# Optimization experiments

Hardware: AMD Instinct MI355X
Metric: run time of the kernel (lower is better)

The kernel has to match this reference:

```python
import math
import jax, jax.numpy as jnp
from jax import lax

D_MODEL = 2048
BATCH = 4
SEQ = 4096
DEPTH = 2

QBLOCK = 128
RMS_EPS = 1e-6
NEG_INF = -1e30
D_FF = 5632

MLA_HEADS = 4
MLA_Q_RANK = 512
MLA_KV_RANK = 256
MLA_NOPE = 128
MLA_ROPE = 64
MLA_V = 128
ROPE_THETA = 10000.0

DIFF_HEADS = 4
DIFF_QK = 64
DIFF_V = 128

NSA_HEADS = 4
NSA_D = 128
NSA_CMP_LEN = 32
NSA_CMP_STRIDE = 16
NSA_SEL_BLOCK = 64
NSA_N_SELECT = 16
NSA_WINDOW = 512
NSA_FORCE_BONUS = 1e4

SB_HEADS = 4
SB_D = 128

N_ALIBI_HEADS = DIFF_HEADS + NSA_HEADS
MIX_WIDTH = MLA_HEADS * MLA_V + DIFF_HEADS * DIFF_V + NSA_HEADS * NSA_D + SB_HEADS * SB_D

IN_SIZES = (
    MLA_Q_RANK, MLA_KV_RANK, MLA_ROPE,
    DIFF_HEADS * 2 * DIFF_QK, DIFF_HEADS * 2 * DIFF_QK, DIFF_HEADS * DIFF_V,
    NSA_HEADS * NSA_D, NSA_D, NSA_D, NSA_D, NSA_D, NSA_D, NSA_D, NSA_HEADS * 3,
    SB_HEADS * SB_D, SB_HEADS * SB_D, SB_HEADS * SB_D,
)
D_IN = sum(IN_SIZES)


def _in_offsets():
    offs, acc = [], 0
    for w in IN_SIZES[:-1]:
        acc += w
        offs.append(acc)
    return offs


def _rms(x, g):
    xf = x.astype(jnp.float32)
    y = xf * lax.rsqrt(jnp.mean(xf * xf, axis=-1, keepdims=True) + RMS_EPS)
    return (y * g.astype(jnp.float32)).astype(x.dtype)


def _swiglu(x, w_gate, w_up, w_down):
    return (jax.nn.silu(x @ w_gate) * (x @ w_up)) @ w_down


def _heads(x, h):
    b, s, c = x.shape
    return x.reshape(b, s, h, c // h).transpose(0, 2, 1, 3)


def _merge(x):
    b, h, s, d = x.shape
    return x.transpose(0, 2, 1, 3).reshape(b, s, h * d)


def _to_qblocks(x):
    b, h, s, d = x.shape
    return x.reshape(b, h, s // QBLOCK, QBLOCK, d).transpose(2, 0, 1, 3, 4)


def _from_qblocks(y):
    nb, b, h, qb, d = y.shape
    return y.transpose(1, 2, 0, 3, 4).reshape(b, h, nb * qb, d)


def _sweep(fn, *qs):
    nb = qs[0].shape[2] // QBLOCK
    out = lax.map(lambda a: fn(*a), (jnp.arange(nb), *[_to_qblocks(z) for z in qs]))
    return _from_qblocks(out)


def _masked_softmax(s, mask):
    s = jnp.where(mask, s.astype(jnp.float32), NEG_INF)
    m = jnp.max(s, axis=-1, keepdims=True)
    e = jnp.where(mask, jnp.exp(s - m), 0.0)
    return e / jnp.maximum(jnp.sum(e, axis=-1, keepdims=True), 1e-30)


def _rope(x, cos, sin):
    xf = x.astype(jnp.float32)
    x1, x2 = jnp.split(xf, 2, axis=-1)
    return jnp.concatenate([x1 * cos - x2 * sin, x2 * cos + x1 * sin], axis=-1).astype(x.dtype)


def _alibi_slopes(n):
    return 2.0 ** (-8.0 * jnp.arange(1, n + 1, dtype=jnp.float32) / n)


def _mla(c_q, c_kv, k_rope, cq_norm, ckv_norm, w_uq, w_ukv, qn_norm, qr_norm, kn_norm, kr_norm, o_norm, cos, sin):
    q = _heads(_rms(c_q, cq_norm) @ w_uq, MLA_HEADS)
    kv = _heads(_rms(c_kv, ckv_norm) @ w_ukv, MLA_HEADS)
    q_nope = _rms(q[..., :MLA_NOPE], qn_norm)
    q_rope = _rope(_rms(q[..., MLA_NOPE:], qr_norm), cos, sin)
    k_nope = _rms(kv[..., :MLA_NOPE], kn_norm)
    v = kv[..., MLA_NOPE:]
    k_r = _rope(_rms(k_rope, kr_norm), cos, sin)
    s = q.shape[2]
    kpos = jnp.arange(s)
    scale = (MLA_NOPE + MLA_ROPE) ** -0.5

    def block(i, qn, qr):
        t = i * QBLOCK + jnp.arange(QBLOCK)
        sc = (jnp.einsum('bhqd,bhkd->bhqk', qn, k_nope).astype(jnp.float32)
              + jnp.einsum('bhqr,bkr->bhqk', qr, k_r).astype(jnp.float32)) * scale
        p = _masked_softmax(sc, kpos[None, :] <= t[:, None])
        return jnp.einsum('bhqk,bhkd->bhqd', p.astype(v.dtype), v)

    o = _sweep(block, q_nope, q_rope)
    return _merge(_rms(o, o_norm))


def _diff(q, k, v, q_norm, k_norm, lq1, lk1, lq2, lk2, subln, slopes, lambda_init):
    b, s, _ = q.shape
    f32 = jnp.float32

    def split2(z):
        z = z.reshape(b, s, DIFF_HEADS, 2, DIFF_QK).transpose(3, 0, 2, 1, 4)
        return z[0], z[1]

    q1, q2 = split2(q)
    k1, k2 = split2(k)
    q1, q2 = _rms(q1, q_norm), _rms(q2, q_norm)
    k1, k2 = _rms(k1, k_norm), _rms(k2, k_norm)
    vh = _heads(v, DIFF_HEADS)
    lam = (jnp.exp(jnp.sum(lq1.astype(f32) * lk1.astype(f32)))
           - jnp.exp(jnp.sum(lq2.astype(f32) * lk2.astype(f32))) + lambda_init)
    kpos = jnp.arange(s)
    scale = DIFF_QK ** -0.5

    def block(i, q1b, q2b):
        t = i * QBLOCK + jnp.arange(QBLOCK)
        mask = kpos[None, :] <= t[:, None]
        bias = -slopes[:, None, None] * (t[:, None] - kpos[None, :]).astype(f32)
        s1 = jnp.einsum('bhqd,bhkd->bhqk', q1b, k1).astype(f32) * scale + bias
        s2 = jnp.einsum('bhqd,bhkd->bhqk', q2b, k2).astype(f32) * scale + bias
        p = _masked_softmax(s1, mask) - lam * _masked_softmax(s2, mask)
        return jnp.einsum('bhqk,bhkd->bhqd', p.astype(vh.dtype), vh)

    o = _sweep(block, q1, q2)
    return _merge(_rms(o, subln) * (1.0 - lambda_init))


def _nsa(q, kc_raw, vc_raw, ks, vs, kw, vw, gate_logits, q_norm, pe_k, w_ck, pe_v, w_cv,
         kc_norm, ks_norm, kw_norm, o_norm, slopes):
    b, s, _ = q.shape
    f32 = jnp.float32
    qh = _rms(_heads(q, NSA_HEADS), q_norm)
    gates = jax.nn.sigmoid(gate_logits.astype(f32)).reshape(b, s, NSA_HEADS, 3).transpose(0, 2, 1, 3)

    n_cmp = (s - NSA_CMP_LEN) // NSA_CMP_STRIDE + 1
    c_start = NSA_CMP_STRIDE * jnp.arange(n_cmp)
    tok = c_start[:, None] + jnp.arange(NSA_CMP_LEN)[None, :]
    c_end = c_start + NSA_CMP_LEN - 1

    def compress(z, pe, w):
        blocks = z[:, tok] + pe
        return blocks.reshape(b, n_cmp, NSA_CMP_LEN * NSA_D) @ w

    kc = _rms(compress(kc_raw, pe_k, w_ck), kc_norm)
    vc = compress(vc_raw, pe_v, w_cv)

    n_sb = s // NSA_SEL_BLOCK
    n_sel = min(NSA_N_SELECT, n_sb)
    ks_b = _rms(ks, ks_norm).reshape(b, n_sb, NSA_SEL_BLOCK, NSA_D)
    vs_b = vs.reshape(b, n_sb, NSA_SEL_BLOCK, NSA_D)
    sel_start = NSA_SEL_BLOCK * jnp.arange(n_sb)
    overlap = ((c_start[:, None] < sel_start[None, :] + NSA_SEL_BLOCK)
               & (c_start[:, None] + NSA_CMP_LEN > sel_start[None, :])).astype(f32)

    kw_p = jnp.pad(_rms(kw, kw_norm), ((0, 0), (NSA_WINDOW, 0), (0, 0)))
    vw_p = jnp.pad(vw, ((0, 0), (NSA_WINDOW, 0), (0, 0)))

    scale = NSA_D ** -0.5
    slope4 = slopes[None, :, None, None]
    jb = jnp.arange(n_sb)

    def block(i, qb, gb):
        t = i * QBLOCK + jnp.arange(QBLOCK)
        tf = t.astype(f32)
        sc = (jnp.einsum('bhqd,bnd->bhqn', qb, kc).astype(f32) * scale
              - slope4 * (tf[:, None] - c_end[None, :].astype(f32)))
        pc = _masked_softmax(sc, c_end[None, :] <= t[:, None])
        oc = jnp.einsum('bhqn,bnd->bhqd', pc.astype(vc.dtype), vc).astype(f32)
        imp = jnp.einsum('bhqn,nj->bqj', pc, overlap)
        cur = t // NSA_SEL_BLOCK
        valid = sel_start[None, :] <= t[:, None]
        forced = (jb[None, :] == 0) | (jb[None, :] == cur[:, None]) | (jb[None, :] == cur[:, None] - 1)
        score = jnp.where(valid, imp + jnp.where(forced, NSA_FORCE_BONUS, 0.0), NEG_INF)
        top_val, top_idx = lax.top_k(score, n_sel)
        picked = top_val > 0.5 * NEG_INF
        kg = jax.vmap(lambda kb_, ib_: kb_[ib_])(ks_b, top_idx)
        vg = jax.vmap(lambda vb_, ib_: vb_[ib_])(vs_b, top_idx)
        pos = top_idx[..., None] * NSA_SEL_BLOCK + jnp.arange(NSA_SEL_BLOCK)
        ms = picked[..., None] & (pos <= t[None, :, None, None])
        ss = (jnp.einsum('bhqd,bqnkd->bhqnk', qb, kg).astype(f32) * scale
              - slope4[..., None] * (tf[None, :, None, None] - pos.astype(f32))[:, None])
        m_tok = n_sel * NSA_SEL_BLOCK
        ps = _masked_softmax(ss.reshape(b, NSA_HEADS, QBLOCK, m_tok), ms.reshape(b, 1, QBLOCK, m_tok))
        osel = jnp.einsum('bhqm,bqmd->bhqd', ps.astype(vg.dtype), vg.reshape(b, QBLOCK, m_tok, NSA_D)).astype(f32)
        kwin = lax.dynamic_slice_in_dim(kw_p, i * QBLOCK, QBLOCK + NSA_WINDOW, axis=1)
        vwin = lax.dynamic_slice_in_dim(vw_p, i * QBLOCK, QBLOCK + NSA_WINDOW, axis=1)
        kp = i * QBLOCK - NSA_WINDOW + jnp.arange(QBLOCK + NSA_WINDOW)
        mw = (kp[None, :] <= t[:, None]) & (t[:, None] - kp[None, :] < NSA_WINDOW) & (kp[None, :] >= 0)
        sw = (jnp.einsum('bhqd,bkd->bhqk', qb, kwin).astype(f32) * scale
              - slope4 * (tf[:, None] - kp[None, :].astype(f32)))
        pw = _masked_softmax(sw, mw)
        ow = jnp.einsum('bhqk,bkd->bhqd', pw.astype(vwin.dtype), vwin).astype(f32)
        g = gb.astype(f32)
        o = g[..., 0:1] * oc + g[..., 1:2] * osel + g[..., 2:3] * ow
        return o.astype(qb.dtype)

    o = _sweep(block, qh, gates)
    return _merge(_rms(o, o_norm))


def _stick_breaking(q, k, v, o_norm):
    qh, kh, vh = _heads(q, SB_HEADS), _heads(k, SB_HEADS), _heads(v, SB_HEADS)
    s = qh.shape[2]
    kpos = jnp.arange(s)
    scale = SB_D ** -0.5

    def block(i, qb):
        t = i * QBLOCK + jnp.arange(QBLOCK)
        z = jnp.einsum('bhqd,bhkd->bhqk', qb, kh).astype(jnp.float32) * scale
        mask = kpos[None, :] < t[:, None]
        log_not = jnp.where(mask, jax.nn.log_sigmoid(-z), 0.0)
        after = lax.cumsum(log_not, axis=3, reverse=True) - log_not
        a = jnp.where(mask, jnp.exp(jax.nn.log_sigmoid(z) + after), 0.0)
        return jnp.einsum('bhqk,bhkd->bhqd', a.astype(vh.dtype), vh)

    o = _sweep(block, qh)
    return _merge(_rms(o, o_norm))


def setup_inputs(seed: int = 0) -> dict:
    key = jax.random.key(seed)
    keys = iter(jax.random.split(key, 64))
    L, D, F = DEPTH, D_MODEL, D_FF
    f32 = jnp.float32

    def dense(shape, fan_in):
        return jax.random.normal(next(keys), shape, f32) * fan_in ** -0.5

    def gain(shape):
        return 1.0 + 0.05 * jax.random.normal(next(keys), shape, f32)

    def small(shape, sc):
        return sc * jax.random.normal(next(keys), shape, f32)
# ... rest of the reference not shown
```

## Files before the change

kernel.hip:

```cpp
#include <hip/hip_runtime.h>
#include <hip/hip_cooperative_groups.h>
#include <cstdio>
#include <cstdint>
#include <cmath>
namespace cg = cooperative_groups;
namespace pg8 {
#define PG8_LAS __attribute__((address_space(3)))
typedef unsigned short bf16_t;
typedef short bf16x8 __attribute__((ext_vector_type(8)));
typedef float f32x4 __attribute__((ext_vector_type(4)));
typedef unsigned u32x4 __attribute__((ext_vector_type(4)));
constexpr int BM = 256, BK = 64, HALF = 128, HTB = HALF * BK * 2  , STAGE_BYTES = 8 * HTB, NXCD = 8, WGM = 8;

__host__ __device__ __forceinline__ int lds_byte(int r, int c) { const int st = (r >> 4) * 2 + (c >> 5), rr = r & 15, cc = c & 31, ob = rr * 64 + cc * 2; return st * 1024 + (ob ^ (((ob >> 9) & 1) << 5)); }
__host__ __device__ __forceinline__ void stage_rc(int b, int& R, int& C) { const int st = b / 1024, sb = b % 1024, swz = sb ^ (((sb >> 9) & 1) << 5); R = (st >> 1) * 16 + swz / 64; C = (st & 1) * 32 + (swz % 64) / 2; }
__host__ __device__ __forceinline__ int perm32(int rho) { const int n = rho >> 4, i = rho & 15; return 8 * (i >> 2) + 4 * n + (i & 3); }

struct Unit { int pm, pn; };
struct Gemm { const bf16_t* A; const bf16_t* Bt; int M, N, K, lda; };

struct StaticOrder {
    int nM, nN, nwg, G, c;
    __host__ __device__ void init(int M, int N, int G_, int c_) { nM = M / BM; nN = N / BM; nwg = nM * nN; G = G_; c = c_; }
    __host__ __device__ bool next(int i, Unit& u) const {
        const long L = (long)i * G + c; if (L >= nwg) return false;
        int wgid = (int)L; { const int q = nwg / NXCD, r = nwg % NXCD, xcd = wgid % NXCD, off = wgid / NXCD; wgid = (xcd < r ? xcd * (q + 1) : r * (q + 1) + (xcd - r) * q) + off; }
        const int nig = WGM * nN, gid = wgid / nig, fm = gid * WGM, gsz = (nM - fm) < WGM ? (nM - fm) : WGM;
        u.pm = fm + ((wgid % nig) % gsz); u.pn = (wgid % nig) / gsz; return true;
    }
    __device__ __forceinline__ void a_ready(const Unit&) const {}
    __device__ __forceinline__ void done(const Unit&) const {}
};

__device__ __forceinline__ unsigned cvt_pk_bf16(float lo, float hi) { unsigned r; asm volatile("v_cvt_pk_bf16_f32 %0, %1, %2" : "=v"(r) : "v"(lo), "v"(hi)); return r; }
typedef float f32x2 __attribute__((ext_vector_type(2)));
typedef unsigned u32x2 __attribute__((ext_vector_type(2)));
__device__ __forceinline__ float ssq_rstd(const float* P, int row, int fq) { float s = 0.f;
#pragma unroll
    for (int j = 0; j < 8; ++j) s += P[(size_t)(8 * fq + j) * 16384 + row];
    s += __shfl_xor(s, 16); s += __shfl_xor(s, 32); return 1.0f / sqrtf(s * (1.0f / 2048) + 1e-6f); }
struct EpiStoreBf16 {
    static constexpr bool PERM = true, AFTER_DRAIN = false;
    bf16_t* O; int ldc; int ncols; const float* ssq;
    __device__ __forceinline__ void operator()(const f32x4 (&acc)[2][2][4][2], const Unit& u, int wr, int wc, int fr, int fq) const {
        const int row0 = u.pm * BM + wr * 64 + fr; const int col0 = u.pn * BM + wc * 32 + 8 * fq;
#pragma unroll
        for (int ai = 0; ai < 2; ++ai)
#pragma unroll
            for (int m = 0; m < 4; ++m) { bf16_t* rowp = O + (size_t)(row0 + ai * HALF + m * 16) * ldc;
                const float rs = ssq ? ssq_rstd(ssq, row0 + ai * HALF + m * 16, fq) : 1.0f;
#pragma unroll
                for (int bj = 0; bj < 2; ++bj) { const int c = col0 + bj * HALF;
                    if (c < ncols) { const f32x4 v0 = acc[ai][bj][m][0] * rs, v1 = acc[ai][bj][m][1] * rs; u32x4 w;
                        w.x = cvt_pk_bf16(v0[0], v0[1]); w.y = cvt_pk_bf16(v0[2], v0[3]); w.z = cvt_pk_bf16(v1[0], v1[1]); w.w = cvt_pk_bf16(v1[2], v1[3]);
                        *(u32x4*)(rowp + c) = w; } } }
    }
};
struct EpiSwiGLU {
    static constexpr bool PERM = true, AFTER_DRAIN = false;
    bf16_t* H; int ldc; const float* ssq;
    __device__ __forceinline__ void operator()(const f32x4 (&acc)[2][2][4][2], const Unit& u, int wr, int wc, int fr, int fq) const {
        const int row0 = u.pm * BM + wr * 64 + fr; const int col0 = u.pn * HALF + wc * 32 + 8 * fq;
#pragma unroll
        for (int ai = 0; ai < 2; ++ai)
#pragma unroll
            for (int m = 0; m < 4; ++m) { bf16_t* rowp = H + (size_t)(row0 + ai * HALF + m * 16) * ldc + col0;
                float r[8]; const float rs = ssq ? ssq_rstd(ssq, row0 + ai * HALF + m * 16, fq) : 1.0f;
#pragma unroll
                for (int n = 0; n < 2; ++n)
#pragma unroll
                    for (int e = 0; e < 4; ++e) { const float g = acc[ai][0][m][n][e] * rs, up = acc[ai][1][m][n][e] * rs;
                        r[n * 4 + e] = g * up * __builtin_amdgcn_rcpf(1.0f + __expf(-g)); }
                u32x4 w; w.x = cvt_pk_bf16(r[0], r[1]); w.y = cvt_pk_bf16(r[2], r[3]); w.z = cvt_pk_bf16(r[4], r[5]); w.w = cvt_pk_bf16(r[6], r[7]);
                *(u32x4*)rowp = w; }
    }
};
struct EpiResid {
    static constexpr bool PERM = false, AFTER_DRAIN = false;
    const float* base; float* out; int ldc; float alpha; bf16_t* xn; float* ssq;
    __device__ __forceinline__ void operator()(const f32x4 (&acc)[2][2][4][2], const Unit& u, int wr, int wc, int fr, int fq) const {
        const int row0 = u.pm * BM + wr * 64 + fr; const int col0 = u.pn * BM + wc * 32 + 4 * fq;
#pragma unroll
        for (int ai = 0; ai < 2; ++ai)
#pragma unroll
            for (int m = 0; m < 4; ++m) { const int row = row0 + ai * HALF + m * 16; const size_t off = (size_t)row * ldc + col0; float ss = 0.f;
#pragma unroll
                for (int bj = 0; bj < 2; ++bj)
#pragma unroll
                    for (int n = 0; n < 2; ++n) { const f32x4 b = *(const f32x4*)(base + off + bj * HALF + n * 16); const f32x4 o = b + acc[ai][bj][m][n] * alpha;
                        *(f32x4*)(out + off + bj * HALF + n * 16) = o; ss += (o[0] * o[0] + o[1] * o[1]) + (o[2] * o[2] + o[3] * o[3]);
                        if (xn) { u32x2 w; w.x = cvt_pk_bf16(o[0], o[1]); w.y = cvt_pk_bf16(o[2], o[3]); *(u32x2*)(xn + off + bj * HALF + n * 16) = w; } }
                if (ssq) { ss += __shfl_xor(ss, 16); ss += __shfl_xor(ss, 32); if (fq == 0) ssq[(size_t)(u.pn * 4 + wc) * 16384 + row] = ss; } }
    }
};

struct EpiAny {
    static constexpr bool AFTER_DRAIN = false;
    int mode; bf16_t* O; int ldc; int ncols; const float* base; float* out; float alpha; bf16_t* xn; float* ssq;
    __device__ __forceinline__ bool perm() const { return mode != 2; }
    __device__ __forceinline__ void operator()(const f32x4 (&acc)[2][2][4][2], const Unit& u, int wr, int wc, int fr, int fq) const {
#ifndef NO_E0
        if (mode == 0) { EpiStoreBf16 e{O, ldc, ncols, ssq}; e(acc, u, wr, wc, fr, fq); }
#endif
#ifndef NO_E1
        if (mode == 1) { EpiSwiGLU e{O, ldc, ssq}; e(acc, u, wr, wc, fr, fq); }
#endif
#ifndef NO_E2
        if (mode == 2) { EpiResid e{base, out, ldc, alpha, xn, ssq}; e(acc, u, wr, wc, fr, fq); }
#endif
    }
};
template <class Epi, class Sched, bool ALIGN_EPI = false, bool SP2 = false>
__device__ __forceinline__ void gemm_phase(PG8_LAS unsigned char* lds, const Gemm g, const Sched& S, const Epi& E) {
    int tid = threadIdx.x; asm volatile("" : "+v"(tid)); const int wid = __builtin_amdgcn_readfirstlane(tid >> 6), lane = tid & 63, wr = wid >> 2, wc = wid & 3, fr = lane & 15, fq = lane >> 4;
    const int K = g.K, nt = K / BK;
    unsigned voffA[2], voffB[2];
#pragma unroll
    for (int i = 0; i < 2; ++i) { int R, C; stage_rc(tid * 16 + i * 8192, R, C); const int Rb = E.perm() ? ((R & ~31) + perm32(R & 31)) : R;
        voffA[i] = (unsigned)(R * g.lda + C) * 2u; voffB[i] = (unsigned)(Rb * K + C) * 2u; }
    const size_t kstep = (size_t)(BK * 2);
    const size_t hstep = (size_t)HALF * K * 2;
    const size_t tstep = 2 * hstep; const size_t hstepA = (size_t)HALF * g.lda * 2, tstepA = 2 * hstepA;
    const unsigned ldsw = (unsigned)wid * 1024u;
// ... 114 lines not shown
typedef float f32x16 __attribute__((ext_vector_type(16)));
typedef unsigned u32x4 __attribute__((ext_vector_type(4)));
typedef unsigned u32x2 __attribute__((ext_vector_type(2)));

constexpr int NTOK = 16384, SEQ = 4096, DM = 2048, DFF = 5632, NU = 5376  , NLAYER = 2;
constexpr float EPS = 1e-6f, LOG2E = 1.4426950408889634f;
constexpr int U_CQ = 0, U_CKV = 512, U_KR = 768, U_DQ = 832, U_DK = 1344, U_DV = 1856, U_NQ = 2368, U_KC = 2880, U_VC = 3008, U_KS = 3136, U_VS = 3264,
              U_KW = 3392, U_VW = 3520, U_SQ = 3648, U_SK = 4160, U_SV = 4672, U_G = 5184;
constexpr size_t MiB = 1u << 20;
constexpr size_t W_GU1 = 0, W_D1 = 44 * MiB, W_IN = 66 * MiB, W_UQ = 87 * MiB, W_UKV = 88 * MiB, W_CK = 89 * MiB, W_CV = 90 * MiB, W_OUT = 92 * MiB, W_GU2 = 100 * MiB,
                 W_D2 = 144 * MiB, W_LAYER = 166 * MiB;
constexpr size_t WS_CTL = 0, WS_W = 1 * MiB, WS_XN = WS_W + 2 * W_LAYER  , WS_HID = WS_XN + 64 * MiB  ,
                 WS_QM = WS_HID + 176 * MiB  , WS_KM = WS_QM + 24 * MiB, WS_KVR = WS_KM + 24 * MiB, WS_VTM = WS_KVR + 32 * MiB, WS_VTD = WS_VTM + 16 * MiB,
                 WS_VTS = WS_VTD + 16 * MiB, WS_VTVS = WS_VTS + 16 * MiB, WS_VTVW = WS_VTVS + 4 * MiB, WS_AK = WS_VTVW + 4 * MiB, WS_AV = WS_AK + 8 * MiB,
                 WS_KC = WS_AV + 9 * MiB, WS_VCR = WS_KC + 1 * MiB, WS_VTVC = WS_VCR + 1 * MiB, WS_STASH = WS_VTVC + 1 * MiB  , WS_END = WS_STASH + 32 * MiB;
static_assert(WS_END + 2 * MiB <= 764 * MiB, "workspace map");

DI float bf2f(unsigned b) { return __uint_as_float(b << 16); }
typedef float f32x2_t __attribute__((ext_vector_type(2))); typedef __bf16 bf16x2_t __attribute__((ext_vector_type(2)));
DI unsigned pk2(float lo, float hi) { f32x2_t v = {lo, hi}; bf16x2_t b = __builtin_convertvector(v, bf16x2_t); return __builtin_bit_cast(unsigned, b); }
DI float wave_sum(float v) {
#pragma unroll
    for (int o = 1; o < 64; o <<= 1) v += __shfl_xor(v, o);
    return v; }
template <int W> DI float grp_sum(float v) {
#pragma unroll
    for (int o = 1; o < W; o <<= 1) v += __shfl_xor(v, o);
    return v; }
DI void ld8(const bf16_t* p, float (&f)[8]) { const u32x4 v = *(const u32x4*)p;
    f[0] = bf2f(v.x & 0xffffu); f[1] = bf2f(v.x >> 16); f[2] = bf2f(v.y & 0xffffu); f[3] = bf2f(v.y >> 16);
    f[4] = bf2f(v.z & 0xffffu); f[5] = bf2f(v.z >> 16); f[6] = bf2f(v.w & 0xffffu); f[7] = bf2f(v.w >> 16); }
// ... 1 lines not shown
DI float ssq8(const float (&f)[8]) { float s = 0.f;
#pragma unroll
    for (int e = 0; e < 8; ++e) s += f[e] * f[e];
    return s; }
DI int otid() { int t = (int)threadIdx.x; asm volatile("" : "+v"(t)); return t; }
#define LDS_WAIT() asm volatile("s_waitcnt lgkmcnt(0)" ::: "memory")

struct Args { const float* in[38]; float* out; unsigned char* ws; float inv_freq[32]; int ph_lo, ph_hi; };

struct Ctx {
    int layer; const Args* a; unsigned char* ws;
    DI unsigned char* wl() const { return ws + WS_W + (size_t)layer * W_LAYER; }
#define CTX_PTR(name, off) DI bf16_t* name() const { return (bf16_t*)(ws + (off)); }
    CTX_PTR(XN, WS_XN) CTX_PTR(MIX, WS_XN) CTX_PTR(HID, WS_HID) CTX_PTR(U, WS_HID) CTX_PTR(QM, WS_QM) CTX_PTR(KM, WS_KM) CTX_PTR(KVR, WS_KVR) CTX_PTR(VTM, WS_VTM)
    CTX_PTR(VTD, WS_VTD) CTX_PTR(VTS, WS_VTS) CTX_PTR(VTVS, WS_VTVS) CTX_PTR(VTVW, WS_VTVW) CTX_PTR(AK, WS_AK) CTX_PTR(AV, WS_AV) CTX_PTR(KC, WS_KC) CTX_PTR(VCR, WS_VCR)
    CTX_PTR(VTVC, WS_VTVC) CTX_PTR(XNB, WS_QM)
    DI float* SSQ(int) const { return (float*)(ws + WS_END); }
#undef CTX_PTR
};
DI Ctx make_ctx(const Args& a, int layer) { Ctx c; c.layer = layer; c.a = &a; c.ws = a.ws; return c; }

struct WDesc { const float* W; const float* gain; bf16_t* WT; int K, N, mode; float cscale; };
DI int wt_out_row(int mode, int c) {
    if (mode == 1) return 256 * (c >> 7) + (c & 127);
    if (mode == 2) return 256 * (c >> 7) + 128 + (c & 127);
    if (mode == 3) return c < 3648 ? c : (c < 3660 ? U_G + (c - 3648) : c - 12);
    return c;
}
DI void wt_item(const WDesc& d, LAS float* scr, int item, int lane) {
    const int nblk = (d.N + 31) >> 5, kb = item / nblk, nb = item - kb * nblk, k0 = 64 * kb, n0 = 32 * nb;
    const int c = n0 + (lane & 31); const bool cv = c < d.N;
    float cs = 1.f; if (d.mode == 3 && c >= 3660 && c < 4172) cs = d.cscale;
// ... 22 lines not shown
        if (r < WI_G) { d = WDesc{a.in[2] + oDF, a.in[1] + oD, (bf16_t*)(wl + W_GU1), DM, DFF, 1, 1.f}; }
        else if ((r -= WI_G) < WI_G) { d = WDesc{a.in[3] + oDF, a.in[1] + oD, (bf16_t*)(wl + W_GU1), DM, DFF, 2, 1.f}; }
        else if ((r -= WI_G) < WI_D) { d = WDesc{a.in[4] + oDF, nullptr, (bf16_t*)(wl + W_D1), DFF, DM, 0, 1.f}; }
        else if ((r -= WI_D) < WI_IN) { d = WDesc{a.in[6] + (size_t)L * DM * 5196, a.in[5] + oD, (bf16_t*)(wl + W_IN), DM, 5196, 3, 0.08838834764831845f * LOG2E}; }
        else if ((r -= WI_IN) < WI_UQ) { d = WDesc{a.in[9] + (size_t)L * 512 * 768, a.in[7] + (size_t)L * 512, (bf16_t*)(wl + W_UQ), 512, 768, 0, 1.f}; }
        else if ((r -= WI_UQ) < WI_UKV) { d = WDesc{a.in[10] + (size_t)L * 256 * 1024, a.in[8] + (size_t)L * 256, (bf16_t*)(wl + W_UKV), 256, 1024, 0, 1.f}; }
        else if ((r -= WI_UKV) < WI_C) { d = WDesc{a.in[25] + (size_t)L * 4096 * 128, nullptr, (bf16_t*)(wl + W_CK), 4096, 128, 0, 1.f}; }
        else if ((r -= WI_C) < WI_C) { d = WDesc{a.in[27] + (size_t)L * 4096 * 128, nullptr, (bf16_t*)(wl + W_CV), 4096, 128, 0, 1.f}; }
        else if ((r -= WI_C) < WI_OUT) { d = WDesc{a.in[33] + (size_t)L * DM * DM, nullptr, (bf16_t*)(wl + W_OUT), DM, DM, 0, 1.f}; }
        else if ((r -= WI_OUT) < WI_G) { d = WDesc{a.in[35] + oDF, a.in[34] + oD, (bf16_t*)(wl + W_GU2), DM, DFF, 1, 1.f}; }
        else if ((r -= WI_G) < WI_G) { d = WDesc{a.in[36] + oDF, a.in[34] + oD, (bf16_t*)(wl + W_GU2), DM, DFF, 2, 1.f}; }
        else { r -= WI_G; d = WDesc{a.in[37] + oDF, nullptr, (bf16_t*)(wl + W_D2), DFF, DM, 0, 1.f}; }
        wt_item(d, scr, r, lane);
    }
}
DI void norm_rows(const float* src, bf16_t* xn, float* ssq, int gw, int NGW, int lane) {
    for (int m = gw; m < NTOK; m += NGW) {
        const f32x4* xr = (const f32x4*)(src + (size_t)m * DM) + lane; f32x4 v[8]; float s = 0.f;
#pragma unroll
        for (int j = 0; j < 8; ++j) { v[j] = xr[64 * j]; s += (v[j].x * v[j].x + v[j].y * v[j].y) + (v[j].z * v[j].z + v[j].w * v[j].w); }
        s = wave_sum(s); if (lane < 32) ssq[(size_t)lane * NTOK + m] = (lane == 0) ? s : 0.f;
        u32x2* o = (u32x2*)(xn + (size_t)m * DM) + lane;
#pragma unroll
        for (int j = 0; j < 8; ++j) { u32x2 w; w.x = pk2(v[j].x, v[j].y); w.y = pk2(v[j].z, v[j].w); o[64 * j] = w; }
    }
}
DI void up8(const u32x4 v, float (&f)[8]) {
    f[0] = bf2f(v.x & 0xffffu); f[1] = bf2f(v.x >> 16); f[2] = bf2f(v.y & 0xffffu); f[3] = bf2f(v.y >> 16);
    f[4] = bf2f(v.z & 0xffffu); f[5] = bf2f(v.z >> 16); f[6] = bf2f(v.w & 0xffffu); f[7] = bf2f(v.w >> 16); }
DI void rope_cs(float ang, float& c, float& s) { const double rev = (double)ang * 0.15915494309189535; const float fr = (float)(rev - __builtin_rint(rev));
    s = __builtin_amdgcn_sinf(fr); c = __builtin_amdgcn_cosf(fr); }
DI void transpose64(const bf16_t* src_row, bf16_t* dst_lane, size_t dpitch) {
#pragma unroll
    for (int i = 0; i < 8; ++i) { const u32x4 v = *(const u32x4*)(src_row + 8 * i); bf16_t* d = dst_lane + (size_t)(8 * i) * dpitch;
        d[0] = (bf16_t)(v.x & 0xffffu); d[dpitch] = (bf16_t)(v.x >> 16); d[2 * dpitch] = (bf16_t)(v.y & 0xffffu); d[3 * dpitch] = (bf16_t)(v.y >> 16);
        d[4 * dpitch] = (bf16_t)(v.z & 0xffffu); d[5 * dpitch] = (bf16_t)(v.z >> 16); d[6 * dpitch] = (bf16_t)(v.w & 0xffffu); d[7 * dpitch] = (bf16_t)(v.w >> 16); }
}
DI void fix1(const Ctx& C, int gw, int NGW, int lane) {
    const Args& a = *C.a; const int L = C.layer;
// ... 258 lines not shown
        if (which == 0) stash_store(stash, o, tid); else stash_add(stash, o, tid);
    }
    finish_write(o, a.in[22] + L * 128, 1.0f - lam_init, C.MIX() + ((size_t)b * SEQ + t0) * DM + 512 + hd * 128, DM, r, h);
}
DI float softplus2(float z) { return fmaxf(z, 0.f) + __builtin_amdgcn_logf(1.0f + __builtin_amdgcn_exp2f(-fabsf(z))); }
DI void unit_sb(LAS unsigned char* lds, const Ctx& C, int b, int hd, int qb) {
    const int tid = otid(), lane = tid & 63, w = __builtin_amdgcn_readfirstlane(tid >> 6), r = lane & 31, h = lane >> 5;
    const int t0 = qb * 256 + w * 32, t = t0 + r; const size_t tok = (size_t)b * SEQ + t;
    bf16x8 qf[8];
#pragma unroll
    for (int ks = 0; ks < 8; ++ks) qf[ks] = *(const bf16x8*)(C.U() + tok * NU + U_SQ + hd * 128 + 16 * ks + 8 * h);
    const bf16_t* kbase = C.U() + (size_t)b * SEQ * NU + U_SK + hd * 128; const bf16_t* vbase = C.VTS() + (size_t)((b * 4 + hd) * 128) * SEQ;
    f32x16 o[4]; zero_o(o); float cum = 0.f;
    const int nt = 4 * qb + 4;
    Pre P; prefetch<128>(tid, P, kbase + (size_t)(nt - 1) * 64 * NU, NU, vbase + (nt - 1) * 64, SEQ, true);
    for (int j = nt - 1; j >= 0; --j) {
        __syncthreads(); commit<128>(tid, P, lds, true); __syncthreads();
        if (j > 0) prefetch<128>(tid, P, kbase + (size_t)(j - 1) * 64 * NU, NU, vbase + (j - 1) * 64, SEQ, true);
        const int kv0 = 64 * j;
        if (kv0 < t0 + 31) { f32x16 p0, p1; qk<128>(p0, p1, lds, qf, r, h);
            const int d0 = kv0 + 4 * h - t; f32x16 s0, s1;
#pragma unroll
            for (int e = 0; e < 16; ++e) { const int dk = d0 + (e & 3) + 8 * (e >> 2); s0[e] = (dk < 0) ? softplus2(p0[e]) : 0.f; s1[e] = (dk + 32 < 0) ? softplus2(p1[e]) : 0.f; }
            float Gs[8], Go[8];
#pragma unroll
            for (int k = 0; k < 4; ++k) { Gs[k] = (s0[4 * k] + s0[4 * k + 1]) + (s0[4 * k + 2] + s0[4 * k + 3]); Gs[k + 4] = (s1[4 * k] + s1[4 * k + 1]) + (s1[4 * k + 2] + s1[4 * k + 3]); }
#pragma unroll
            for (int k = 0; k < 8; ++k) Go[k] = __shfl_xor(Gs[k], 32);
            float T = 0.f;
#pragma unroll
            for (int k = 7; k >= 0; --k) { float base = cum - T - (h == 0 ? Go[k] : 0.f);
                if (k < 4) {
// ... 1 lines not shown
                    const int dk = d0 + 8 * k;
                    p0[4 * k + 3] = (dk + 3 < 0) ? __builtin_amdgcn_exp2f(p0[4 * k + 3] - s0[4 * k + 3] + e3) : 0.f;
                    p0[4 * k + 2] = (dk + 2 < 0) ? __builtin_amdgcn_exp2f(p0[4 * k + 2] - s0[4 * k + 2] + e2) : 0.f;
                    p0[4 * k + 1] = (dk + 1 < 0) ? __builtin_amdgcn_exp2f(p0[4 * k + 1] - s0[4 * k + 1] + e1) : 0.f;
                    p0[4 * k + 0] = (dk + 0 < 0) ? __builtin_amdgcn_exp2f(p0[4 * k + 0] - s0[4 * k + 0] + e0) : 0.f;
                } else { const int kk = k - 4;
                    float e3 = base;            float e2 = e3 - s1[4 * kk + 3]; float e1 = e2 - s1[4 * kk + 2]; float e0 = e1 - s1[4 * kk + 1];
                    const int dk = d0 + 8 * k;
                    p1[4 * kk + 3] = (dk + 3 < 0) ? __builtin_amdgcn_exp2f(p1[4 * kk + 3] - s1[4 * kk + 3] + e3) : 0.f;
                    p1[4 * kk + 2] = (dk + 2 < 0) ? __builtin_amdgcn_exp2f(p1[4 * kk + 2] - s1[4 * kk + 2] + e2) : 0.f;
                    p1[4 * kk + 1] = (dk + 1 < 0) ? __builtin_amdgcn_exp2f(p1[4 * kk + 1] - s1[4 * kk + 1] + e1) : 0.f;
                    p1[4 * kk + 0] = (dk + 0 < 0) ? __builtin_amdgcn_exp2f(p1[4 * kk + 0] - s1[4 * kk + 0] + e0) : 0.f; }
                T += Gs[k] + Go[k]; }
            cum -= T;
            pv(o, p0, p1, lds, r, h); }
    }
    finish_write(o, C.a->in[32] + C.layer * 128, 1.f, C.MIX() + ((size_t)b * SEQ + t0) * DM + 1536 + hd * 128, DM, r, h);
}
DI void cmp_bias_mask(f32x16& p0, f32x16& p1, int n0, int t, int h, float slope2) {
    const int c0 = 16 * (n0 + 4 * h) + 31 - t;
#pragma unroll
    for (int e = 0; e < 16; ++e) { const int ce = c0 + 16 * ((e & 3) + 8 * (e >> 2));
        p0[e] = (ce > 0) ? NEG : fmaf(slope2, (float)ce, p0[e]); p1[e] = (ce + 512 > 0) ? NEG : fmaf(slope2, (float)(ce + 512), p1[e]); }
}
DI void unit_nsa(LAS unsigned char* lds, const Ctx& C, int b, int qb) {
    const int tid = otid(), lane = tid & 63, w = __builtin_amdgcn_readfirstlane(tid >> 6), r = lane & 31, h = lane >> 5, hd = w >> 1, qh = w & 1;
    LAS float* wsf = (LAS float*)(lds + OFF_WS + w * 256); LAS float* imp = (LAS float*)(lds + OFF_IMP); LAS unsigned long long* sel = (LAS unsigned long long*)(lds + OFF_SEL);
    const int t0 = qb * 64 + qh * 32, t = t0 + r, ql = qh * 32 + r; const size_t tok = (size_t)b * SEQ + t;
    bf16x8 qf[8];
#pragma unroll
// ... 167 lines not shown
            else XB_SPIN(xb_ld(&bar[XB_TOPGEN]) == tg, bar);
            __builtin_amdgcn_fence(__ATOMIC_ACQUIRE, "agent");
            xb_add(&bar[XB_XGEN(b.x)], 1u);
            asm volatile("s_waitcnt vmcnt(0)" ::: "memory");
        } else {
            XB_SPIN(xb_ld(&bar[XB_XGEN(b.x)]) == gen, bar);
            __builtin_amdgcn_fence(__ATOMIC_ACQUIRE, "agent");
            asm volatile("s_waitcnt vmcnt(0)" ::: "memory");
        }
    }
    __syncthreads();
}

struct GemmDesc { const bf16_t* A; int lda; const void* Bt; int M, N, K; pg8::EpiAny E; int crot; };
DI GemmDesc get_gemm(const Ctx& C, const Args& a, int s, int gi) {
    unsigned char* wl = C.wl(); float* hres = a.out; GemmDesc d; d.crot = 0; const int L = C.layer;
    d.E.mode = 0; d.E.O = nullptr; d.E.ldc = 0; d.E.ncols = 0; d.E.base = nullptr; d.E.out = nullptr; d.E.alpha = 0.f; d.E.xn = nullptr; d.E.ssq = nullptr;
    if (s == 0) { d.A = C.XN(); d.lda = DM; d.Bt = wl + W_GU1; d.M = NTOK; d.N = 2 * DFF; d.K = DM; d.E.mode = 1; d.E.O = C.HID(); d.E.ldc = DFF; d.E.ssq = C.SSQ(3 * L); }
    else if (s == 8) { d.A = C.XNB(); d.lda = DM; d.Bt = wl + W_GU2; d.M = NTOK; d.N = 2 * DFF; d.K = DM; d.E.mode = 1; d.E.O = C.HID(); d.E.ldc = DFF; d.E.ssq = C.SSQ(2 + 3 * L); }
    else if (s == 1) { d.A = C.HID(); d.lda = DFF; d.Bt = wl + W_D1; d.M = NTOK; d.N = DM; d.K = DFF; d.E.mode = 2;
        d.E.base = (L == 0) ? a.in[0] : hres; d.E.out = hres; d.E.ldc = DM; d.E.alpha = 0.5f; d.E.xn = C.XN(); d.E.ssq = C.SSQ(1 + 3 * L); }
    else if (s == 9) { d.A = C.HID(); d.lda = DFF; d.Bt = wl + W_D2; d.M = NTOK; d.N = DM; d.K = DFF; d.E.mode = 2;
        d.E.base = hres; d.E.out = hres; d.E.ldc = DM; d.E.alpha = 0.5f; if (L + 1 < NLAYER) { d.E.xn = C.XN(); d.E.ssq = C.SSQ(3 + 3 * L); } }
    else if (s == 2) { d.A = C.XN(); d.lda = DM; d.Bt = wl + W_IN; d.M = NTOK; d.N = NU; d.K = DM; d.E.O = C.U(); d.E.ldc = NU; d.E.ncols = NU; d.E.ssq = C.SSQ(1 + 3 * L); }
    else if (s == 7) { d.A = C.MIX(); d.lda = DM; d.Bt = wl + W_OUT; d.M = NTOK; d.N = DM; d.K = DM; d.E.mode = 2; d.E.base = hres; d.E.out = hres; d.E.ldc = DM; d.E.alpha = 1.0f;
        d.E.xn = C.XNB(); d.E.ssq = C.SSQ(2 + 3 * L); }
    else if (gi == 0) { d.A = C.U() + U_CQ; d.lda = NU; d.Bt = wl + W_UQ; d.M = NTOK; d.N = 768; d.K = 512; d.E.O = C.QM(); d.E.ldc = 768; d.E.ncols = 768; }
    else if (gi == 1) { d.A = C.U() + U_CKV; d.lda = NU; d.Bt = wl + W_UKV; d.M = NTOK; d.N = 1024; d.K = 256; d.E.O = C.KVR(); d.E.ldc = 1024; d.E.ncols = 1024; }
    else if (gi == 2) { d.A = C.AK(); d.lda = 4096; d.Bt = wl + W_CK; d.M = 1024; d.N = 256; d.K = 4096; d.E.O = C.KC(); d.E.ldc = 128; d.E.ncols = 128; d.crot = 192; }
    else { d.A = C.AV(); d.lda = 4096; d.Bt = wl + W_CV; d.M = 1024; d.N = 256; d.K = 4096; d.E.O = C.VCR(); d.E.ldc = 128; d.E.ncols = 128; d.crot = 200; }
    return d;
}
__global__ void __launch_bounds__(512, 2) mega_fwd(Args a) {
    extern __shared__ __attribute__((aligned(16))) unsigned char lds_raw[];
    LAS unsigned char* lds = (LAS unsigned char*)lds_raw;
    cg::grid_group grid = cg::this_grid();
    const int NSTEP = 1 + 10 * NLAYER;
    volatile LAS unsigned* MISC = (volatile LAS unsigned*)(lds + 131072 + 320);
    if (threadIdx.x < 32) MISC[threadIdx.x] = 0u;
    __syncthreads();
#pragma unroll 1
    for (int step = 0; step < NSTEP; ++step) {
        if (step >= a.ph_lo && step < a.ph_hi) {
            const int tid = otid(), lane = tid & 63, wave = __builtin_amdgcn_readfirstlane(tid >> 6);
            const int G = gridDim.x, c = blockIdx.x, gw = c * 8 + wave, NGW = G * 8;
            if (step == 0) {
                { const XcdBarrier b0 = xcd_barrier_post((unsigned*)(a.ws + WS_CTL) + 1024, MISC + 8); if (threadIdx.x == 0) MISC[10] = b0.x; }
#ifndef NO_P0
                for (int rep = 0; rep < (PROBE_DOUBLE == 3 ? 2 : 1); ++rep) p0_weights(a, lds, gw, NGW, wave, lane);
                norm_rows(a.in[0], (bf16_t*)(a.ws + WS_XN), (float*)(a.ws + WS_END), gw, NGW, lane);
#endif
            }
            else {
                const int L = (step - 1) / 10, s = (step - 1) - 10 * L; const Ctx C = make_ctx(a, L);
                const int ng = (s == 0 || s == 1 || s == 2 || s == 7 || s == 8 || s == 9) ? 1 : (s == 4 ? 4 : 0);
                if (ng) {
#pragma unroll 1
                    for (int gi0 = 0; gi0 < ng * ((PROBE_DOUBLE == 2 && (s == 0 || s == 8)) ? 2 : 1); ++gi0) { const int gi = gi0 % ng; const GemmDesc d = get_gemm(C, a, s, gi);
                        pg8::Gemm g{d.A, (const bf16_t*)d.Bt, d.M, d.N, d.K, d.lda}; pg8::StaticOrder S; S.init(d.M, d.N, G, (c + G - (d.crot % G)) % G);
                        pg8::gemm_phase<pg8::EpiAny, pg8::StaticOrder, true, true>(lds, g, S, d.E); }
                }
#ifndef NO_FIX
                else if (s == 3) fix1(C, gw, NGW, lane);
                else if (s == 5) fix2(C, gw, NGW, lane);
#endif
                else if (s == 6) { att::attn_phase(lds, C, (unsigned*)(a.ws + WS_CTL) + 64 + 64 * L);
#if PROBE_DOUBLE == 1
                    att::attn_phase(lds, C, (unsigned*)(a.ws + WS_CTL) + 256 + 64 * L);
#endif
                }
            }
        }
        if (step >= a.ph_lo && step + 1 < a.ph_hi && step + 1 < NSTEP) { if (step == 0) grid.sync(); else { XcdBarrier bar; bar.bar = (unsigned*)(a.ws + WS_CTL) + 1024; bar.st = MISC + 8; bar.x = MISC[10]; xcd_barrier(bar); } }
    }
}

extern "C" void kernel_launch(void* const* d_in, const int* in_sizes, int n_in, void* d_out, int out_size, void* d_ws, size_t ws_size, hipStream_t stream) {
    static int grid = 0;
    if (grid == 0) {
        if (n_in != 38 || out_size != NTOK * DM || ws_size < WS_END + 2 * MiB) { fprintf(stderr, "kernel_launch: unexpected shapes (n_in %d, out %d, ws %zu, need %zu)\n", n_in, out_size, ws_size, (size_t)WS_END); grid = -1; return; }
        int dev = 0, cus = 0, per_cu = 0;
        if (hipGetDevice(&dev) != hipSuccess || hipDeviceGetAttribute(&cus, hipDeviceAttributeMultiprocessorCount, dev) != hipSuccess) { grid = -1; return; }
        if (hipFuncSetAttribute((const void*)mega_fwd, hipFuncAttributeMaxDynamicSharedMemorySize, LDS_BYTES) != hipSuccess) { fprintf(stderr, "kernel_launch: hipFuncSetAttribute failed\n"); grid = -1; return; }
        if (hipOccupancyMaxActiveBlocksPerMultiprocessor(&per_cu, (const void*)mega_fwd, 512, LDS_BYTES) != hipSuccess || per_cu < 1) { fprintf(stderr, "kernel_launch: occupancy query says %d\n", per_cu); (void)hipGetLastError(); }
        grid = cus;
    }
    if (grid < 0) return;
    (void)hipMemsetAsync((char*)d_ws + WS_CTL, 0, 32768, stream);
    Args a{};
    for (int i = 0; i < 38; ++i) a.in[i] = (const float*)d_in[i];
    a.out = (float*)d_out; a.ws = (unsigned char*)d_ws;
    for (int i = 0; i < 32; ++i) a.inv_freq[i] = (float)pow(10000.0, -(double)(2 * i) / 64.0);
    a.ph_lo = 0; a.ph_hi = 1 << 20;
    void* args[] = {&a};
    hipError_t e = hipLaunchCooperativeKernel((const void*)mega_fwd, dim3(grid), dim3(512), args, LDS_BYTES, stream);
// ... 3 lines not shown
```

Before: 7.591 ms.

## Replace fused-epilogue RMS statistics with separate norm phases; add stick-breaking early exit

```diff
diff --git a/kernel.hip b/kernel.hip
--- a/kernel.hip
+++ b/kernel.hip
@@ -34,42 +34,36 @@
 
 __device__ __forceinline__ unsigned cvt_pk_bf16(float lo, float hi) { unsigned r; asm volatile("v_cvt_pk_bf16_f32 %0, %1, %2" : "=v"(r) : "v"(lo), "v"(hi)); return r; }
 typedef float f32x2 __attribute__((ext_vector_type(2)));
-typedef unsigned u32x2 __attribute__((ext_vector_type(2)));
-__device__ __forceinline__ float ssq_rstd(const float* P, int row, int fq) { float s = 0.f;
-#pragma unroll
-    for (int j = 0; j < 8; ++j) s += P[(size_t)(8 * fq + j) * 16384 + row];
-    s += __shfl_xor(s, 16); s += __shfl_xor(s, 32); return 1.0f / sqrtf(s * (1.0f / 2048) + 1e-6f); }
 struct EpiStoreBf16 {
     static constexpr bool PERM = true, AFTER_DRAIN = false;
-    bf16_t* O; int ldc; int ncols; const float* ssq;
+    bf16_t* O; int ldc; int ncols;
     __device__ __forceinline__ void operator()(const f32x4 (&acc)[2][2][4][2], const Unit& u, int wr, int wc, int fr, int fq) const {
         const int row0 = u.pm * BM + wr * 64 + fr; const int col0 = u.pn * BM + wc * 32 + 8 * fq;
 #pragma unroll
         for (int ai = 0; ai < 2; ++ai)
 #pragma unroll
             for (int m = 0; m < 4; ++m) { bf16_t* rowp = O + (size_t)(row0 + ai * HALF + m * 16) * ldc;
-                const float rs = ssq ? ssq_rstd(ssq, row0 + ai * HALF + m * 16, fq) : 1.0f;
 #pragma unroll
                 for (int bj = 0; bj < 2; ++bj) { const int c = col0 + bj * HALF;
-                    if (c < ncols) { const f32x4 v0 = acc[ai][bj][m][0] * rs, v1 = acc[ai][bj][m][1] * rs; u32x4 w;
+                    if (c < ncols) { const f32x4 v0 = acc[ai][bj][m][0], v1 = acc[ai][bj][m][1]; u32x4 w;
                         w.x = cvt_pk_bf16(v0[0], v0[1]); w.y = cvt_pk_bf16(v0[2], v0[3]); w.z = cvt_pk_bf16(v1[0], v1[1]); w.w = cvt_pk_bf16(v1[2], v1[3]);
                         *(u32x4*)(rowp + c) = w; } } }
     }
 };
 struct EpiSwiGLU {
     static constexpr bool PERM = true, AFTER_DRAIN = false;
-    bf16_t* H; int ldc; const float* ssq;
+    bf16_t* H; int ldc;
     __device__ __forceinline__ void operator()(const f32x4 (&acc)[2][2][4][2], const Unit& u, int wr, int wc, int fr, int fq) const {
         const int row0 = u.pm * BM + wr * 64 + fr; const int col0 = u.pn * HALF + wc * 32 + 8 * fq;
 #pragma unroll
         for (int ai = 0; ai < 2; ++ai)
 #pragma unroll
             for (int m = 0; m < 4; ++m) { bf16_t* rowp = H + (size_t)(row0 + ai * HALF + m * 16) * ldc + col0;
-                float r[8]; const float rs = ssq ? ssq_rstd(ssq, row0 + ai * HALF + m * 16, fq) : 1.0f;
+                float r[8];
 #pragma unroll
                 for (int n = 0; n < 2; ++n)
 #pragma unroll
-                    for (int e = 0; e < 4; ++e) { const float g = acc[ai][0][m][n][e] * rs, up = acc[ai][1][m][n][e] * rs;
+                    for (int e = 0; e < 4; ++e) { const float g = acc[ai][0][m][n][e], up = acc[ai][1][m][n][e];
                         r[n * 4 + e] = g * up * __builtin_amdgcn_rcpf(1.0f + __expf(-g)); }
                 u32x4 w; w.x = cvt_pk_bf16(r[0], r[1]); w.y = cvt_pk_bf16(r[2], r[3]); w.z = cvt_pk_bf16(r[4], r[5]); w.w = cvt_pk_bf16(r[6], r[7]);
                 *(u32x4*)rowp = w; }
@@ -77,36 +71,34 @@
 };
 struct EpiResid {
     static constexpr bool PERM = false, AFTER_DRAIN = false;
-    const float* base; float* out; int ldc; float alpha; bf16_t* xn; float* ssq;
+    const float* base; float* out; int ldc; float alpha;
     __device__ __forceinline__ void operator()(const f32x4 (&acc)[2][2][4][2], const Unit& u, int wr, int wc, int fr, int fq) const {
         const int row0 = u.pm * BM + wr * 64 + fr; const int col0 = u.pn * BM + wc * 32 + 4 * fq;
 #pragma unroll
         for (int ai = 0; ai < 2; ++ai)
 #pragma unroll
-            for (int m = 0; m < 4; ++m) { const int row = row0 + ai * HALF + m * 16; const size_t off = (size_t)row * ldc + col0; float ss = 0.f;
+            for (int m = 0; m < 4; ++m) { const size_t off = (size_t)(row0 + ai * HALF + m * 16) * ldc + col0;
 #pragma unroll
                 for (int bj = 0; bj < 2; ++bj)
 #pragma unroll
-                    for (int n = 0; n < 2; ++n) { const f32x4 b = *(const f32x4*)(base + off + bj * HALF + n * 16); const f32x4 o = b + acc[ai][bj][m][n] * alpha;
-                        *(f32x4*)(out + off + bj * HALF + n * 16) = o; ss += (o[0] * o[0] + o[1] * o[1]) + (o[2] * o[2] + o[3] * o[3]);
-                        if (xn) { u32x2 w; w.x = cvt_pk_bf16(o[0], o[1]); w.y = cvt_pk_bf16(o[2], o[3]); *(u32x2*)(xn + off + bj * HALF + n * 16) = w; } }
-                if (ssq) { ss += __shfl_xor(ss, 16); ss += __shfl_xor(ss, 32); if (fq == 0) ssq[(size_t)(u.pn * 4 + wc) * 16384 + row] = ss; } }
+                    for (int n = 0; n < 2; ++n) { const f32x4 b = *(const f32x4*)(base + off + bj * HALF + n * 16);
+                        *(f32x4*)(out + off + bj * HALF + n * 16) = b + acc[ai][bj][m][n] * alpha; } }
     }
 };
 
 struct EpiAny {
     static constexpr bool AFTER_DRAIN = false;
-    int mode; bf16_t* O; int ldc; int ncols; const float* base; float* out; float alpha; bf16_t* xn; float* ssq;
+    int mode; bf16_t* O; int ldc; int ncols; const float* base; float* out; float alpha;
     __device__ __forceinline__ bool perm() const { return mode != 2; }
     __device__ __forceinline__ void operator()(const f32x4 (&acc)[2][2][4][2], const Unit& u, int wr, int wc, int fr, int fq) const {
 #ifndef NO_E0
-        if (mode == 0) { EpiStoreBf16 e{O, ldc, ncols, ssq}; e(acc, u, wr, wc, fr, fq); }
+        if (mode == 0) { EpiStoreBf16 e{O, ldc, ncols}; e(acc, u, wr, wc, fr, fq); }
 #endif
 #ifndef NO_E1
-        if (mode == 1) { EpiSwiGLU e{O, ldc, ssq}; e(acc, u, wr, wc, fr, fq); }
+        if (mode == 1) { EpiSwiGLU e{O, ldc}; e(acc, u, wr, wc, fr, fq); }
 #endif
 #ifndef NO_E2
-        if (mode == 2) { EpiResid e{base, out, ldc, alpha, xn, ssq}; e(acc, u, wr, wc, fr, fq); }
+        if (mode == 2) { EpiResid e{base, out, ldc, alpha}; e(acc, u, wr, wc, fr, fq); }
 #endif
     }
 };
@@ -251,7 +243,7 @@
                  WS_QM = WS_HID + 176 * MiB  , WS_KM = WS_QM + 24 * MiB, WS_KVR = WS_KM + 24 * MiB, WS_VTM = WS_KVR + 32 * MiB, WS_VTD = WS_VTM + 16 * MiB,
                  WS_VTS = WS_VTD + 16 * MiB, WS_VTVS = WS_VTS + 16 * MiB, WS_VTVW = WS_VTVS + 4 * MiB, WS_AK = WS_VTVW + 4 * MiB, WS_AV = WS_AK + 8 * MiB,
                  WS_KC = WS_AV + 9 * MiB, WS_VCR = WS_KC + 1 * MiB, WS_VTVC = WS_VCR + 1 * MiB, WS_STASH = WS_VTVC + 1 * MiB  , WS_END = WS_STASH + 32 * MiB;
-static_assert(WS_END + 2 * MiB <= 764 * MiB, "workspace map");
+static_assert(WS_END <= 762 * MiB, "workspace map");
 
 DI float bf2f(unsigned b) { return __uint_as_float(b << 16); }
 typedef float f32x2_t __attribute__((ext_vector_type(2))); typedef __bf16 bf16x2_t __attribute__((ext_vector_type(2)));
@@ -283,8 +275,7 @@
 #define CTX_PTR(name, off) DI bf16_t* name() const { return (bf16_t*)(ws + (off)); }
     CTX_PTR(XN, WS_XN) CTX_PTR(MIX, WS_XN) CTX_PTR(HID, WS_HID) CTX_PTR(U, WS_HID) CTX_PTR(QM, WS_QM) CTX_PTR(KM, WS_KM) CTX_PTR(KVR, WS_KVR) CTX_PTR(VTM, WS_VTM)
     CTX_PTR(VTD, WS_VTD) CTX_PTR(VTS, WS_VTS) CTX_PTR(VTVS, WS_VTVS) CTX_PTR(VTVW, WS_VTVW) CTX_PTR(AK, WS_AK) CTX_PTR(AV, WS_AV) CTX_PTR(KC, WS_KC) CTX_PTR(VCR, WS_VCR)
-    CTX_PTR(VTVC, WS_VTVC) CTX_PTR(XNB, WS_QM)
-    DI float* SSQ(int) const { return (float*)(ws + WS_END); }
+    CTX_PTR(VTVC, WS_VTVC)
 #undef CTX_PTR
 };
 DI Ctx make_ctx(const Args& a, int layer) { Ctx c; c.layer = layer; c.a = &a; c.ws = a.ws; return c; }
@@ -337,15 +328,15 @@
         wt_item(d, scr, r, lane);
     }
 }
-DI void norm_rows(const float* src, bf16_t* xn, float* ssq, int gw, int NGW, int lane) {
+DI void norm_rows(const float* src, bf16_t* xn, int gw, int NGW, int lane) {
     for (int m = gw; m < NTOK; m += NGW) {
         const f32x4* xr = (const f32x4*)(src + (size_t)m * DM) + lane; f32x4 v[8]; float s = 0.f;
 #pragma unroll
         for (int j = 0; j < 8; ++j) { v[j] = xr[64 * j]; s += (v[j].x * v[j].x + v[j].y * v[j].y) + (v[j].z * v[j].z + v[j].w * v[j].w); }
-        s = wave_sum(s); if (lane < 32) ssq[(size_t)lane * NTOK + m] = (lane == 0) ? s : 0.f;
+        const float rstd = 1.0f / sqrtf(wave_sum(s) * (1.0f / DM) + EPS);
         u32x2* o = (u32x2*)(xn + (size_t)m * DM) + lane;
 #pragma unroll
-        for (int j = 0; j < 8; ++j) { u32x2 w; w.x = pk2(v[j].x, v[j].y); w.y = pk2(v[j].z, v[j].w); o[64 * j] = w; }
+        for (int j = 0; j < 8; ++j) { u32x2 w; w.x = pk2(v[j].x * rstd, v[j].y * rstd); w.y = pk2(v[j].z * rstd, v[j].w * rstd); o[64 * j] = w; }
     }
 }
 DI void up8(const u32x4 v, float (&f)[8]) {
@@ -634,8 +625,14 @@
     f32x16 o[4]; zero_o(o); float cum = 0.f;
     const int nt = 4 * qb + 4;
     Pre P; prefetch<128>(tid, P, kbase + (size_t)(nt - 1) * 64 * NU, NU, vbase + (nt - 1) * 64, SEQ, true);
+    LAS int* votes = (LAS int*)(lds + OFF_MISC + 16);
     for (int j = nt - 1; j >= 0; --j) {
-        __syncthreads(); commit<128>(tid, P, lds, true); __syncthreads();
+        __syncthreads();
+        if (j < nt - 1) { int alld = 1;
+#pragma unroll
+            for (int i = 0; i < 8; ++i) alld &= votes[i];
+            if (__builtin_amdgcn_readfirstlane(alld)) break; }
+        commit<128>(tid, P, lds, true); __syncthreads();
         if (j > 0) prefetch<128>(tid, P, kbase + (size_t)(j - 1) * 64 * NU, NU, vbase + (j - 1) * 64, SEQ, true);
         const int kv0 = 64 * j;
         if (kv0 < t0 + 31) { f32x16 p0, p1; qk<128>(p0, p1, lds, qf, r, h);
@@ -667,6 +664,7 @@
                 T += Gs[k] + Go[k]; }
             cum -= T;
             pv(o, p0, p1, lds, r, h); }
+        { const int dn = __all(cum < -160.0f) ? 1 : 0; if (lane == 0) votes[w] = dn; }
     }
     finish_write(o, C.a->in[32] + C.layer * 128, 1.f, C.MIX() + ((size_t)b * SEQ + t0) * DM + 1536 + hd * 128, DM, r, h);
 }
@@ -864,17 +862,13 @@
 
 struct GemmDesc { const bf16_t* A; int lda; const void* Bt; int M, N, K; pg8::EpiAny E; int crot; };
 DI GemmDesc get_gemm(const Ctx& C, const Args& a, int s, int gi) {
-    unsigned char* wl = C.wl(); float* hres = a.out; GemmDesc d; d.crot = 0; const int L = C.layer;
-    d.E.mode = 0; d.E.O = nullptr; d.E.ldc = 0; d.E.ncols = 0; d.E.base = nullptr; d.E.out = nullptr; d.E.alpha = 0.f; d.E.xn = nullptr; d.E.ssq = nullptr;
-    if (s == 0) { d.A = C.XN(); d.lda = DM; d.Bt = wl + W_GU1; d.M = NTOK; d.N = 2 * DFF; d.K = DM; d.E.mode = 1; d.E.O = C.HID(); d.E.ldc = DFF; d.E.ssq = C.SSQ(3 * L); }
-    else if (s == 8) { d.A = C.XNB(); d.lda = DM; d.Bt = wl + W_GU2; d.M = NTOK; d.N = 2 * DFF; d.K = DM; d.E.mode = 1; d.E.O = C.HID(); d.E.ldc = DFF; d.E.ssq = C.SSQ(2 + 3 * L); }
-    else if (s == 1) { d.A = C.HID(); d.lda = DFF; d.Bt = wl + W_D1; d.M = NTOK; d.N = DM; d.K = DFF; d.E.mode = 2;
-        d.E.base = (L == 0) ? a.in[0] : hres; d.E.out = hres; d.E.ldc = DM; d.E.alpha = 0.5f; d.E.xn = C.XN(); d.E.ssq = C.SSQ(1 + 3 * L); }
-    else if (s == 9) { d.A = C.HID(); d.lda = DFF; d.Bt = wl + W_D2; d.M = NTOK; d.N = DM; d.K = DFF; d.E.mode = 2;
-        d.E.base = hres; d.E.out = hres; d.E.ldc = DM; d.E.alpha = 0.5f; if (L + 1 < NLAYER) { d.E.xn = C.XN(); d.E.ssq = C.SSQ(3 + 3 * L); } }
-    else if (s == 2) { d.A = C.XN(); d.lda = DM; d.Bt = wl + W_IN; d.M = NTOK; d.N = NU; d.K = DM; d.E.O = C.U(); d.E.ldc = NU; d.E.ncols = NU; d.E.ssq = C.SSQ(1 + 3 * L); }
-    else if (s == 7) { d.A = C.MIX(); d.lda = DM; d.Bt = wl + W_OUT; d.M = NTOK; d.N = DM; d.K = DM; d.E.mode = 2; d.E.base = hres; d.E.out = hres; d.E.ldc = DM; d.E.alpha = 1.0f;
-        d.E.xn = C.XNB(); d.E.ssq = C.SSQ(2 + 3 * L); }
+    unsigned char* wl = C.wl(); float* hres = a.out; GemmDesc d; d.crot = 0;
+    d.E.mode = 0; d.E.O = nullptr; d.E.ldc = 0; d.E.ncols = 0; d.E.base = nullptr; d.E.out = nullptr; d.E.alpha = 0.f;
+    if (s == 0 || s == 10) { d.A = C.XN(); d.lda = DM; d.Bt = wl + (s == 0 ? W_GU1 : W_GU2); d.M = NTOK; d.N = 2 * DFF; d.K = DM; d.E.mode = 1; d.E.O = C.HID(); d.E.ldc = DFF; }
+    else if (s == 1 || s == 11) { d.A = C.HID(); d.lda = DFF; d.Bt = wl + (s == 1 ? W_D1 : W_D2); d.M = NTOK; d.N = DM; d.K = DFF; d.E.mode = 2;
+        d.E.base = (s == 1 && C.layer == 0) ? a.in[0] : hres; d.E.out = hres; d.E.ldc = DM; d.E.alpha = 0.5f; }
+    else if (s == 3) { d.A = C.XN(); d.lda = DM; d.Bt = wl + W_IN; d.M = NTOK; d.N = NU; d.K = DM; d.E.O = C.U(); d.E.ldc = NU; d.E.ncols = NU; }
+    else if (s == 8) { d.A = C.MIX(); d.lda = DM; d.Bt = wl + W_OUT; d.M = NTOK; d.N = DM; d.K = DM; d.E.mode = 2; d.E.base = hres; d.E.out = hres; d.E.ldc = DM; d.E.alpha = 1.0f; }
     else if (gi == 0) { d.A = C.U() + U_CQ; d.lda = NU; d.Bt = wl + W_UQ; d.M = NTOK; d.N = 768; d.K = 512; d.E.O = C.QM(); d.E.ldc = 768; d.E.ncols = 768; }
     else if (gi == 1) { d.A = C.U() + U_CKV; d.lda = NU; d.Bt = wl + W_UKV; d.M = NTOK; d.N = 1024; d.K = 256; d.E.O = C.KVR(); d.E.ldc = 1024; d.E.ncols = 1024; }
     else if (gi == 2) { d.A = C.AK(); d.lda = 4096; d.Bt = wl + W_CK; d.M = 1024; d.N = 256; d.K = 4096; d.E.O = C.KC(); d.E.ldc = 128; d.E.ncols = 128; d.crot = 192; }
@@ -885,7 +879,7 @@
     extern __shared__ __attribute__((aligned(16))) unsigned char lds_raw[];
     LAS unsigned char* lds = (LAS unsigned char*)lds_raw;
     cg::grid_group grid = cg::this_grid();
-    const int NSTEP = 1 + 10 * NLAYER;
+    const int NSTEP = 13 * NLAYER;
     volatile LAS unsigned* MISC = (volatile LAS unsigned*)(lds + 131072 + 320);
     if (threadIdx.x < 32) MISC[threadIdx.x] = 0u;
     __syncthreads();
@@ -898,23 +892,26 @@
                 { const XcdBarrier b0 = xcd_barrier_post((unsigned*)(a.ws + WS_CTL) + 1024, MISC + 8); if (threadIdx.x == 0) MISC[10] = b0.x; }
 #ifndef NO_P0
                 for (int rep = 0; rep < (PROBE_DOUBLE == 3 ? 2 : 1); ++rep) p0_weights(a, lds, gw, NGW, wave, lane);
-                norm_rows(a.in[0], (bf16_t*)(a.ws + WS_XN), (float*)(a.ws + WS_END), gw, NGW, lane);
+                norm_rows(a.in[0], (bf16_t*)(a.ws + WS_XN), gw, NGW, lane);
 #endif
             }
             else {
-                const int L = (step - 1) / 10, s = (step - 1) - 10 * L; const Ctx C = make_ctx(a, L);
-                const int ng = (s == 0 || s == 1 || s == 2 || s == 7 || s == 8 || s == 9) ? 1 : (s == 4 ? 4 : 0);
+                const int L = (step - 1) / 13, s = (step - 1) - 13 * L; const Ctx C = make_ctx(a, L);
+                const int ng = (s == 0 || s == 1 || s == 3 || s == 8 || s == 10 || s == 11) ? 1 : (s == 5 ? 4 : 0);
                 if (ng) {
 #pragma unroll 1
-                    for (int gi0 = 0; gi0 < ng * ((PROBE_DOUBLE == 2 && (s == 0 || s == 8)) ? 2 : 1); ++gi0) { const int gi = gi0 % ng; const GemmDesc d = get_gemm(C, a, s, gi);
+                    for (int gi0 = 0; gi0 < ng * ((PROBE_DOUBLE == 2 && (s == 0 || s == 10)) ? 2 : 1); ++gi0) { const int gi = gi0 % ng; const GemmDesc d = get_gemm(C, a, s, gi);
                         pg8::Gemm g{d.A, (const bf16_t*)d.Bt, d.M, d.N, d.K, d.lda}; pg8::StaticOrder S; S.init(d.M, d.N, G, (c + G - (d.crot % G)) % G);
                         pg8::gemm_phase<pg8::EpiAny, pg8::StaticOrder, true, true>(lds, g, S, d.E); }
                 }
+#ifndef NO_NORM
+                else if (s == 2 || s == 9 || s == 12) norm_rows(a.out, C.XN(), gw, NGW, lane);
+#endif
 #ifndef NO_FIX
-                else if (s == 3) fix1(C, gw, NGW, lane);
-                else if (s == 5) fix2(C, gw, NGW, lane);
-#endif
-                else if (s == 6) { att::attn_phase(lds, C, (unsigned*)(a.ws + WS_CTL) + 64 + 64 * L);
+                else if (s == 4) fix1(C, gw, NGW, lane);
+                else if (s == 6) fix2(C, gw, NGW, lane);
+#endif
+                else if (s == 7) { att::attn_phase(lds, C, (unsigned*)(a.ws + WS_CTL) + 64 + 64 * L);
 #if PROBE_DOUBLE == 1
                     att::attn_phase(lds, C, (unsigned*)(a.ws + WS_CTL) + 256 + 64 * L);
 #endif
@@ -928,7 +925,7 @@
 extern "C" void kernel_launch(void* const* d_in, const int* in_sizes, int n_in, void* d_out, int out_size, void* d_ws, size_t ws_size, hipStream_t stream) {
     static int grid = 0;
     if (grid == 0) {
-        if (n_in != 38 || out_size != NTOK * DM || ws_size < WS_END + 2 * MiB) { fprintf(stderr, "kernel_launch: unexpected shapes (n_in %d, out %d, ws %zu, need %zu)\n", n_in, out_size, ws_size, (size_t)WS_END); grid = -1; return; }
+        if (n_in != 38 || out_size != NTOK * DM || ws_size < WS_END) { fprintf(stderr, "kernel_launch: unexpected shapes (n_in %d, out %d, ws %zu, need %zu)\n", n_in, out_size, ws_size, (size_t)WS_END); grid = -1; return; }
         int dev = 0, cus = 0, per_cu = 0;
         if (hipGetDevice(&dev) != hipSuccess || hipDeviceGetAttribute(&cus, hipDeviceAttributeMultiprocessorCount, dev) != hipSuccess) { grid = -1; return; }
         if (hipFuncSetAttribute((const void*)mega_fwd, hipFuncAttributeMaxDynamicSharedMemorySize, LDS_BYTES) != hipSuccess) { fprintf(stderr, "kernel_launch: hipFuncSetAttribute failed\n"); grid = -1; return; }
```

Result: faster. 6.853 ms (-9.7%).
